# Kernel optimization log

Measured on AMD Instinct MI355X. Metric: run time of the kernel, lower is better.

Reference implementation:

```python
import jax, jax.numpy as jnp
from jax import lax
import numpy as np

D_MODEL = 1024
BATCH = 2
SEQ = 8192
DEPTH = 1
DEC_BATCH = 128
DEC_SEQ = 8
PAST_LEN = 2048
PAGE_SIZE = 128

H_FOX = 8
DH_FOX = 64
FOX_BLOCK = 128
FOX_BIAS_CENTER = 2.0
H_GLA = 4
DK_GLA = 64
DV_GLA = 128
GLA_GATE_RANK = 16
GLA_TAU = 16.0
GLA_CHUNK = 64
N_MEM = 256
H_MEM = 4
DH_MEM = D_MODEL // H_MEM
N_KEYS = 128
N_EXPERTS = N_KEYS * N_KEYS
H_PEER = 8
D_KEY = 256
PEER_TOPK = 16
PEER_BLOCK = 256

EPS = 1e-6
NEG_INF = -1e30
FOX_W = H_FOX * DH_FOX
GLA_KW = H_GLA * DK_GLA
GLA_VW = H_GLA * DV_GLA
MIX_W = FOX_W + GLA_VW
IN_SIZES = (FOX_W, FOX_W, FOX_W, H_FOX, GLA_KW, GLA_KW, GLA_VW, GLA_GATE_RANK, GLA_VW)
D_IN = sum(IN_SIZES)


def rmsnorm(x, g):
    xf = x.astype(jnp.float32)
    y = xf * lax.rsqrt(jnp.mean(xf * xf, axis=-1, keepdims=True) + EPS)
    return (y * g.astype(jnp.float32)).astype(x.dtype)


def mixer_inputs(h, w_in, b_fox_f, w_gla_gate2, b_gla_gate):
    B, L, _ = h.shape
    splits = [int(s) for s in np.cumsum(IN_SIZES)[:-1]]
    fq, fk, fv, ff, gq, gk, gv, gg, gr = jnp.split(h @ w_in, splits, axis=-1)
    fq = fq.reshape(B, L, H_FOX, DH_FOX)
    fk = fk.reshape(B, L, H_FOX, DH_FOX)
    fv = fv.reshape(B, L, H_FOX, DH_FOX)
    logf = jax.nn.log_sigmoid((ff + b_fox_f).astype(jnp.float32))
    gq = gq.reshape(B, L, H_GLA, DK_GLA) * (DK_GLA ** -0.5)
    gk = gk.reshape(B, L, H_GLA, DK_GLA)
    gv = gv.reshape(B, L, H_GLA, DV_GLA)
    z = (gg @ w_gla_gate2 + b_gla_gate).astype(jnp.float32)
    log_a = (jax.nn.log_sigmoid(z) / GLA_TAU).reshape(B, L, H_GLA, DK_GLA)
    return fq, fk, fv, logf, gq, gk, gv, log_a, gr


def fox_prompt(q, k, v, logf):
    B, L, H, Dh = q.shape
    scale = Dh ** -0.5
    c_t = jnp.cumsum(logf, axis=1).transpose(0, 2, 1)
    nb = L // FOX_BLOCK
    qb = q.reshape(B, nb, FOX_BLOCK, H, Dh).transpose(1, 0, 2, 3, 4)
    cb = c_t.reshape(B, H, nb, FOX_BLOCK).transpose(2, 0, 1, 3)
    starts = jnp.arange(nb, dtype=jnp.int32) * FOX_BLOCK
    k_pos = jnp.arange(L, dtype=jnp.int32)

    def block(args):
        qi, ci, s0 = args
        s = jnp.einsum('bqhd,bkhd->bhqk', qi, k).astype(jnp.float32) * scale
        s = s + ci[..., :, None] - c_t[:, :, None, :]
        q_pos = s0 + jnp.arange(FOX_BLOCK, dtype=jnp.int32)
        s = jnp.where(k_pos[None, :] <= q_pos[:, None], s, NEG_INF)
        p = jax.nn.softmax(s, axis=-1).astype(v.dtype)
        return jnp.einsum('bhqk,bkhd->bqhd', p, v)

    o = lax.map(block, (qb, cb, starts))
    return o.transpose(1, 0, 2, 3, 4).reshape(B, L, H * Dh)


def fox_sample(q, k, v, logf, k_past, v_past, logf_past):
    B, L, H, Dh = q.shape
    P = k_past.shape[1]
    scale = Dh ** -0.5
    c_past = jnp.cumsum(logf_past.astype(jnp.float32), axis=1).transpose(0, 2, 1)
    c_new = c_past[:, :, -1:] + jnp.cumsum(logf, axis=1).transpose(0, 2, 1)
    s_past = jnp.einsum('bqhd,bkhd->bhqk', q, k_past).astype(jnp.float32) * scale
    s_past = s_past + c_new[..., :, None] - c_past[:, :, None, :]
    s_new = jnp.einsum('bqhd,bkhd->bhqk', q, k).astype(jnp.float32) * scale
    s_new = s_new + c_new[..., :, None] - c_new[:, :, None, :]
    s_new = jnp.where(jnp.tril(jnp.ones((L, L), dtype=bool)), s_new, NEG_INF)
    p = jax.nn.softmax(jnp.concatenate([s_past, s_new], axis=-1), axis=-1).astype(v.dtype)
    o = jnp.einsum('bhqk,bkhd->bqhd', p[..., :P], v_past) + jnp.einsum('bhqk,bkhd->bqhd', p[..., P:], v)
    return o.reshape(B, L, H * Dh)


def gla_chunk_size(L):
    return GLA_CHUNK if L % GLA_CHUNK == 0 else L


def gla_chunked(q, k, v, log_a, s0, chunk):
    B, L, H, dk = q.shape
    dv = v.shape[-1]
    n = L // chunk

    def blk(t):
        return t.astype(jnp.float32).reshape(B, n, chunk, H, t.shape[-1]).transpose(0, 3, 1, 2, 4)

    q, k, v, la = blk(q), blk(k), blk(v), blk(log_a)
    b = jnp.cumsum(la, axis=3)
    b_last = b[:, :, :, -1:, :]
    q_dec = q * jnp.exp(b)
    att = jnp.einsum('bhncd,bhnsd->bhncs', q_dec, k * jnp.exp(-b))
    att = jnp.where(jnp.tril(jnp.ones((chunk, chunk), dtype=bool)), att, 0.0)
    o_intra = jnp.einsum('bhncs,bhnse->bhnce', att, v)
    chunk_kv = jnp.einsum('bhnsd,bhnse->nbhde', k * jnp.exp(b_last - b), v)
    decay = jnp.exp(b_last[:, :, :, 0, :]).transpose(2, 0, 1, 3)

    def step(S, inp):
        dec, kv = inp
        return dec[..., None] * S + kv, S

    s_final, s_prev = lax.scan(step, s0.astype(jnp.float32), (decay, chunk_kv))
    o_inter = jnp.einsum('bhncd,nbhde->bhnce', q_dec, s_prev)
    o = (o_intra + o_inter).transpose(0, 2, 3, 1, 4).reshape(B, L, H, dv)
    return o, s_final


def mix_out(fox_o, gla_o, gr, g_gla_out, w_out):
    B, L = fox_o.shape[:2]
    gla_n = rmsnorm(gla_o, g_gla_out.reshape(H_GLA, DV_GLA)).reshape(B, L, GLA_VW)
    gla_n = gla_n * jax.nn.silu(gr.astype(jnp.float32))
    merged = jnp.concatenate([fox_o, gla_n.astype(fox_o.dtype)], axis=-1)
    return merged @ w_out


def memory_kv(mem, g_mem, w_mem_k, w_mem_v):
    B, M, _ = mem.shape
    m = rmsnorm(mem, g_mem)
    return (m @ w_mem_k).reshape(B, M, H_MEM, DH_MEM), (m @ w_mem_v).reshape(B, M, H_MEM, DH_MEM)


def cross_attn(h, mk, mv, w_q, w_o):
    B, L, _ = h.shape
    q = (h @ w_q).reshape(B, L, H_MEM, DH_MEM)
    s = jnp.einsum('blhd,bmhd->bhlm', q, mk).astype(jnp.float32) * (DH_MEM ** -0.5)
    p = jax.nn.softmax(s, axis=-1).astype(mv.dtype)
    o = jnp.einsum('bhlm,bmhd->blhd', p, mv).reshape(B, L, H_MEM * DH_MEM)
    return o @ w_o


def peer_ffn(h, w_q, subkeys, u, v):
    shp = h.shape
    hf = h.reshape(-1, shp[-1])
    T = hf.shape[0]
    pad = (-T) % PEER_BLOCK
    hp = jnp.pad(hf, ((0, pad), (0, 0))).reshape(-1, PEER_BLOCK, shp[-1])

    def block(hb):
        q = (hb @ w_q).reshape(PEER_BLOCK, H_PEER, 2, D_KEY // 2)
        s1 = jnp.einsum('thd,kd->thk', q[:, :, 0], subkeys[0]).astype(jnp.float32)
        s2 = jnp.einsum('thd,kd->thk', q[:, :, 1], subkeys[1]).astype(jnp.float32)
        v1, i1 = lax.top_k(s1, PEER_TOPK)
        v2, i2 = lax.top_k(s2, PEER_TOPK)
        cand = (v1[..., :, None] + v2[..., None, :]).reshape(PEER_BLOCK, H_PEER, PEER_TOPK * PEER_TOPK)
        sc, ci = lax.top_k(cand, PEER_TOPK)
        e = (jnp.take_along_axis(i1, ci // PEER_TOPK, axis=-1) * N_KEYS
             + jnp.take_along_axis(i2, ci % PEER_TOPK, axis=-1))
        g = jax.nn.softmax(sc, axis=-1)
        a = jax.nn.gelu(jnp.einsum('thkd,td->thk', u[e], hb).astype(jnp.float32))
        w = (g * a).astype(hb.dtype)
        return jnp.einsum('thk,thkd->td', w, v[e])

    out = lax.map(block, hp).reshape(-1, shp[-1])[:T]
    return out.reshape(shp)


def setup_inputs(seed: int = 0) -> dict:
    key = jax.random.key(seed)
    ks = iter(jax.random.split(key, 32))

    def nrm(shape, scale):
        return jax.random.normal(next(ks), shape, jnp.float32) * scale

    def gain(shape):
        return 1.0 + nrm(shape, 0.02)

    n_pages = PAST_LEN // PAGE_SIZE
    n_pool = (DEC_BATCH * n_pages * 5) // 4
    x_prompt = nrm((BATCH, SEQ, D_MODEL), 1.0)
    x_sample = nrm((DEC_BATCH, DEC_SEQ, D_MODEL), 1.0)
    cache_fox_k = nrm((DEPTH, n_pool, PAGE_SIZE, H_FOX, DH_FOX), 1.0)
    cache_fox_v = nrm((DEPTH, n_pool, PAGE_SIZE, H_FOX, DH_FOX), 1.0)
    cache_fox_logf = jax.nn.log_sigmoid(FOX_BIAS_CENTER + nrm((DEPTH, n_pool, PAGE_SIZE, H_FOX), 1.0))
    state_gla = nrm((DEPTH, DEC_BATCH, H_GLA, DK_GLA, DV_GLA), 1.0)
    cache_mem_k = nrm((DEPTH, DEC_BATCH, N_MEM, H_MEM, DH_MEM), 1.0)
    cache_mem_v = nrm((DEPTH, DEC_BATCH, N_MEM, H_MEM, DH_MEM), 1.0)
    page_table = jax.random.permutation(next(ks), n_pool)[:DEC_BATCH * n_pages]
    page_table = page_table.reshape(DEC_BATCH, n_pages).astype(jnp.int32)
    mem_prompt = nrm((BATCH, N_MEM, D_MODEL), 1.0)
    return {
        'x_prompt': x_prompt,
        'x_sample': x_sample,
        'cache_fox_k': cache_fox_k,
        'cache_fox_v': cache_fox_v,
        'cache_fox_logf': cache_fox_logf,
        'state_gla': state_gla,
        'cache_mem_k': cache_mem_k,
        'cache_mem_v': cache_mem_v,
        'page_table': page_table,
        'mem_prompt': mem_prompt,
        'g_mix': gain((DEPTH, D_MODEL)),
        'w_in': nrm((DEPTH, D_MODEL, D_IN), D_MODEL ** -0.5),
        'b_fox_f': FOX_BIAS_CENTER + nrm((DEPTH, H_FOX), 0.1),
        'w_gla_gate2': nrm((DEPTH, GLA_GATE_RANK, GLA_KW), GLA_GATE_RANK ** -0.5),
        'b_gla_gate': nrm((DEPTH, GLA_KW), 0.1),
        'g_gla_out': gain((DEPTH, GLA_VW)),
        'w_out': nrm((DEPTH, MIX_W, D_MODEL), MIX_W ** -0.5),
        'g_cross': gain((DEPTH, D_MODEL)),
        'g_mem': gain((DEPTH, D_MODEL)),
        'w_mem_k': nrm((DEPTH, D_MODEL, H_MEM * DH_MEM), D_MODEL ** -0.5),
        'w_mem_v': nrm((DEPTH, D_MODEL, H_MEM * DH_MEM), D_MODEL ** -0.5),
        'w_cross_q': nrm((DEPTH, D_MODEL, H_MEM * DH_MEM), D_MODEL ** -0.5),
        'w_cross_o': nrm((DEPTH, H_MEM * DH_MEM, D_MODEL), D_MODEL ** -0.5),
        'g_ffn': gain((DEPTH, D_MODEL)),
        'peer_w_q': nrm((DEPTH, D_MODEL, H_PEER * D_KEY), D_MODEL ** -0.5),
        'peer_subkeys': nrm((DEPTH, 2, N_KEYS, D_KEY // 2), (D_KEY // 2) ** -0.5),
        'peer_u': nrm((DEPTH, N_EXPERTS, D_MODEL), D_MODEL ** -0.5),
        'peer_v': nrm((DEPTH, N_EXPERTS, D_MODEL), D_MODEL ** -0.5),
        'g_final': gain((D_MODEL,)),
    }


def reference(x_prompt, x_sample, cache_fox_k, cache_fox_v, cache_fox_logf, state_gla,
              cache_mem_k, cache_mem_v, page_table, mem_prompt, g_mix, w_in, b_fox_f,
              w_gla_gate2, b_gla_gate, g_gla_out, w_out, g_cross, g_mem, w_mem_k, w_mem_v,
              w_cross_q, w_cross_o, g_ffn, peer_w_q, peer_subkeys, peer_u, peer_v, g_final):
    xp, xs = x_prompt, x_sample
    Bp, Lp = xp.shape[:2]
    Bs, Ls = xs.shape[:2]
    fk_p, fv_p, fl_p, gs_p, mk_p, mv_p = [], [], [], [], [], []
    fk_s, fv_s, fl_s, gs_s = [], [], [], []
# ... rest of the reference not shown
```

## Files before the change

kernel.hip:

```cpp
#define PH_MAX 13
#include <hip/hip_runtime.h>
#include <cstdio>
#include <cstdint>

namespace pg8 {
#define PG8_LAS __attribute__((address_space(3)))
typedef unsigned short bf16_t;
typedef short bf16x8 __attribute__((ext_vector_type(8)));
typedef float f32x4 __attribute__((ext_vector_type(4)));
typedef unsigned u32x4 __attribute__((ext_vector_type(4)));
typedef unsigned u32x2 __attribute__((ext_vector_type(2)));
constexpr int BM = 256, BK = 64, HALF = 128, HTB = HALF * BK * 2  , STAGE_BYTES = 8 * HTB, NXCD = 8, WGM = 8;

__host__ __device__ __forceinline__ int lds_byte(int r, int c) { const int st = (r >> 4) * 2 + (c >> 5), rr = r & 15, cc = c & 31, ob = rr * 64 + cc * 2; return st * 1024 + (ob ^ (((ob >> 9) & 1) << 5)); }
__host__ __device__ __forceinline__ void stage_rc(int b, int& R, int& C) { const int st = b / 1024, sb = b % 1024, swz = sb ^ (((sb >> 9) & 1) << 5); R = (st >> 1) * 16 + swz / 64; C = (st & 1) * 32 + (swz % 64) / 2; }

struct Unit { int pm, pn; };
struct Gemm { const bf16_t* A; const bf16_t* Bt; int lda, ldb, K; };

struct StaticOrder {
    int nM, nN, nwg, G, c;
    __host__ __device__ void init(int M, int N, int G_, int c_) { nM = M / BM; nN = N / BM; nwg = nM * nN; G = G_; c = c_; }
    __host__ __device__ bool next(int i, Unit& u) const {
        const long L = (long)i * G + c; if (L >= nwg) return false;
// ... 1000 lines not shown
        const float* Kb = (const float*)a.in[I_CFK] + (((size_t)pg * PAGE + hf * 64) * 8 + h) * 64; const float* Vb = (const float*)a.in[I_CFV] + (((size_t)pg * PAGE + hf * 64) * 8 + h) * 64;
        dec_chunk<64, 4, 0>(w, qa, Kb, Vb, 512, (const float*)(ws + WS_SUF) + (size_t)(bs * 8 + h) * PASTL + p * PAGE + hf * 64, __builtin_bit_cast(float, __builtin_amdgcn_ds_bpermute(p << 2, __builtin_bit_cast(int, spx))), PL, ln); }
#else
#pragma unroll 1
    for (int pp = 1; pp >= 0; --pp) { const int p = F.wave * 2 + pp; const int pg = __builtin_amdgcn_readfirstlane(pt[bs * NPAGES + p]);
        const float* Kb = (const float*)a.in[I_CFK] + ((size_t)pg * PAGE * 8 + h) * 64; const float* Vb = (const float*)a.in[I_CFV] + ((size_t)pg * PAGE * 8 + h) * 64;
        dec_page_fox(w, qa, Kb, Vb, (const float*)(ws + WS_SUF) + (size_t)(bs * 8 + h) * PASTL + p * PAGE, __builtin_bit_cast(float, __builtin_amdgcn_ds_bpermute(p << 2, __builtin_bit_cast(int, spx))), PL, ln); }
#endif
    dec_park<64>(w, CB + F.wave * WSTR, ln);
    __syncthreads();
    dec_combine<64>(F.wave * 64 + ln, CB, (bf16*)(ws + WS_MERGED) + (size_t)(TP + bs * LS) * DM + h * 64, DM);
    __syncthreads();
}
__device__ __forceinline__ void cross_sample_unit(const Frame& F, const Args& a, int u) {
    unsigned char* ws = a.ws; const int bs = u >> 2, h = u & 3;
    LAS float* PL = (LAS float*)F.lds + F.wave * DEC_PL; LAS float* CB = (LAS float*)F.lds + 8 * DEC_PL; constexpr int WSTR = 16 + 8 * 256;
    bf16x8 qa[8]; dec_load_q<256>(qa, (const bf16*)(ws + WS_QC) + (size_t)(TP + bs * LS) * DM + h * 256, DM, F.lane);
    DecW<256> w; dec_init(w);
    const float* Kb = (const float*)a.in[I_CMK] + ((size_t)(bs * 256 + F.wave * 32) * 4 + h) * 256; const float* Vb = (const float*)a.in[I_CMV] + ((size_t)(bs * 256 + F.wave * 32) * 4 + h) * 256;
#pragma unroll 1
    for (int c = 0; c < 2; ++c) dec_chunk<256, 1, 0>(w, qa, Kb + (size_t)c * 16 * 1024, Vb + (size_t)c * 16 * 1024, 1024, nullptr, 0.f, PL, F.lane);
    dec_park<256>(w, CB + F.wave * WSTR, F.lane);
    __syncthreads();
    dec_combine<256>(F.tid, CB, (bf16*)(ws + WS_OC) + (size_t)(TP + bs * LS) * DM + h * 256, DM);
    __syncthreads();
}


__device__ __forceinline__ void gla_g3_unit(const Frame& F, const Args& a, int u) {
    unsigned char* ws = a.ws;
    const int b = u >> 9, h = (u >> 7) & 3, n = u & 127; const int row0 = b * SEQ + n * 64;
    LAS float* QDT = (LAS float*)F.lds; LAS float* KIT = QDT + 4352; LAS float* LA = KIT + 4352; LAS float* ATT = LA; LAS float* VS = LA + 4352; LAS float* SP = VS + 8192;
#pragma unroll
    for (int i = 0; i < 16; ++i) { const int e = F.tid + NTHR * i; VS[e] = ((const float*)(ws + WS_GV))[(size_t)(row0 + (e >> 7)) * 512 + h * 128 + (e & 127)];
        SP[e] = ((const float*)(ws + WS_GKV))[((size_t)((b * 4 + h) * 128 + n) * 64) * 128 + e]; }
#pragma unroll
    for (int i = 0; i < 8; ++i) { const int e = F.tid + NTHR * i, t = e >> 6, dk = e & 63; const size_t gi = (size_t)(row0 + t) * 256 + h * 64 + dk;
        const float bb = ((const float*)(ws + WS_BB))[gi];
        QDT[dk * 68 + t] = ((const float*)(ws + WS_GQ))[gi] * __expf(bb); KIT[dk * 68 + t] = ((const float*)(ws + WS_GK))[gi] * __expf(-bb); }
    __syncthreads();
    {
        const int tp = F.tid & 31, sq = F.tid >> 5; float acc[2][4];
#pragma unroll
        for (int i = 0; i < 2; ++i)
#pragma unroll
            for (int j = 0; j < 4; ++j) acc[i][j] = 0.f;
        if (4 * sq <= 2 * tp + 1) {
#pragma unroll 8
            for (int dk = 0; dk < 64; ++dk) { const f32x2 q2 = *(const LAS f32x2*)(QDT + dk * 68 + 2 * tp); const f32x4 k4 = *(const LAS f32x4*)(KIT + dk * 68 + 4 * sq);
#pragma unroll
                for (int j = 0; j < 4; ++j) { acc[0][j] += q2.x * k4[j]; acc[1][j] += q2.y * k4[j]; } }
        }
#pragma unroll
        for (int j = 0; j < 4; ++j) { const int s = 4 * sq + j; f32x2 o; o.x = (s <= 2 * tp) ? acc[0][j] : 0.f; o.y = (s <= 2 * tp + 1) ? acc[1][j] : 0.f; *(LAS f32x2*)(ATT + s * 68 + 2 * tp) = o; }
    }
    __syncthreads();
    {
        const int dvq = F.tid & 31, tq = F.tid >> 5; float acc[4][4];
#pragma unroll
        for (int i = 0; i < 4; ++i)
#pragma unroll
            for (int j = 0; j < 4; ++j) acc[i][j] = 0.f;
#pragma unroll 8
        for (int s = 0; s < 64; ++s) { const f32x4 v4 = *(const LAS f32x4*)(VS + s * 128 + 4 * dvq), a4 = *(const LAS f32x4*)(ATT + s * 68 + 4 * tq);
#pragma unroll
            for (int i = 0; i < 4; ++i)
#pragma unroll
                for (int j = 0; j < 4; ++j) acc[i][j] += a4[i] * v4[j]; }
#pragma unroll 8
        for (int dk = 0; dk < 64; ++dk) { const f32x4 v4 = *(const LAS f32x4*)(SP + dk * 128 + 4 * dvq), a4 = *(const LAS f32x4*)(QDT + dk * 68 + 4 * tq);
#pragma unroll
            for (int i = 0; i < 4; ++i)
#pragma unroll
                for (int j = 0; j < 4; ++j) acc[i][j] += a4[i] * v4[j]; }
        __syncthreads();
#pragma unroll
        for (int i = 0; i < 4; ++i) *(LAS f32x4*)(VS + (4 * tq + i) * 128 + 4 * dvq) = (f32x4){acc[i][0], acc[i][1], acc[i][2], acc[i][3]};
    }
    __syncthreads();
#pragma unroll
    for (int rr = 0; rr < 8; ++rr) { const int t = F.wave * 8 + rr; const float v0 = VS[t * 128 + F.lane], v1 = VS[t * 128 + 64 + F.lane];
        const float r = rsqrtf(wave_sum(v0 * v0 + v1 * v1) * (1.f / 128.f) + EPS);
        const float* ggo = (const float*)a.in[I_GGO] + h * 128; const float* gr = (const float*)(ws + WS_GR) + (size_t)(row0 + t) * 512 + h * 128;
        bf16* mo = (bf16*)(ws + WS_MERGED) + (size_t)(row0 + t) * DM + 512 + h * 128;
        mo[F.lane] = (bf16)f2bf(v0 * r * ggo[F.lane] * silu(gr[F.lane])); mo[64 + F.lane] = (bf16)f2bf(v1 * r * ggo[64 + F.lane] * silu(gr[64 + F.lane])); }
    __syncthreads();
}

struct EpiSoftmaxP {
    static constexpr bool PERM = false, AFTER_DRAIN = true;
    const LAS unsigned long long* argp;
    __device__ __forceinline__ void fused(f32x4 (&acc)[2][2][4][2], const Unit&, int wr, int wc, int fr, int fq, PG8_LAS unsigned char* lds, int wid, int lane) const {
        LAS float* PM = (LAS float*)lds; LAS float* PS = PM + 1024;
        const int ub = (int)blockIdx.x; const int ldp = DM;
        bf16* P = (bf16*)((unsigned char*)ld_ptr(argp + N_INPUTS + 1) + WS_PC) + ((size_t)((ub >> 7) & 1) * SEQ + (ub & 31) * 256) * DM + ((ub >> 5) & 3) * 256;
        { int t2 = lane_id(); asm volatile("" : "+v"(t2)); fr = t2 & 15; fq = (t2 >> 4) & 3; }
#pragma unroll
        for (int ai = 0; ai < 2; ++ai)
#pragma unroll
            for (int m = 0; m < 4; ++m) { float mx = -INFINITY;
#pragma unroll
                for (int bj = 0; bj < 2; ++bj)
#pragma unroll
                    for (int n = 0; n < 2; ++n) { const f32x4 x = acc[ai][bj][m][n]; mx = fmaxf(mx, fmaxf(fmaxf(x[0], x[1]), fmaxf(x[2], x[3]))); }
                mx = fmaxf(mx, __shfl_xor(mx, 16)); mx = fmaxf(mx, __shfl_xor(mx, 32));
                if (fq == 0) PM[(ai * 128 + wr * 64 + m * 16 + fr) * 4 + wc] = mx; }
        asm volatile("s_waitcnt lgkmcnt(0)" ::: "memory"); __builtin_amdgcn_s_barrier(); asm volatile("" ::: "memory");
#pragma unroll
        for (int ai = 0; ai < 2; ++ai)
#pragma unroll
            for (int m = 0; m < 4; ++m) { const int r = ai * 128 + wr * 64 + m * 16 + fr; const f32x4 pm = *(const LAS f32x4*)(PM + r * 4);
                const float M = fmaxf(fmaxf(pm[0], pm[1]), fmaxf(pm[2], pm[3])); float s = 0.f;
#pragma unroll
                for (int bj = 0; bj < 2; ++bj)
#pragma unroll
                    for (int n = 0; n < 2; ++n) { f32x4 x = acc[ai][bj][m][n]; x[0] = fexp2(x[0] - M); x[1] = fexp2(x[1] - M); x[2] = fexp2(x[2] - M); x[3] = fexp2(x[3] - M); acc[ai][bj][m][n] = x; s += (x[0] + x[1]) + (x[2] + x[3]); }
                s += __shfl_xor(s, 16); s += __shfl_xor(s, 32);
                if (fq == 0) PS[r * 4 + wc] = s; }
        asm volatile("s_waitcnt lgkmcnt(0)" ::: "memory"); __builtin_amdgcn_s_barrier(); asm volatile("" ::: "memory");
#pragma unroll
        for (int ai = 0; ai < 2; ++ai)
#pragma unroll
            for (int m = 0; m < 4; ++m) { const int r = ai * 128 + wr * 64 + m * 16 + fr; const f32x4 ps = *(const LAS f32x4*)(PS + r * 4); const float inv = 1.f / ((ps[0] + ps[1]) + (ps[2] + ps[3]));
#pragma unroll
                for (int bj = 0; bj < 2; ++bj)
#pragma unroll
                    for (int n = 0; n < 2; ++n) { const f32x4 x = acc[ai][bj][m][n]; v2u o; o.x = pg8::cvt_pk_bf16(x[0] * inv, x[1] * inv); o.y = pg8::cvt_pk_bf16(x[2] * inv, x[3] * inv);
                        *(v2u*)(P + (size_t)r * ldp + bj * 128 + wc * 32 + n * 16 + fq * 4) = o; } }
        asm volatile("s_waitcnt lgkmcnt(0)" ::: "memory"); __builtin_amdgcn_s_barrier(); asm volatile("" ::: "memory");
    }
};

__device__ __forceinline__ void rms_rows_phase(const Frame& F, const float* X, const float* g, bf16* H) {
    const int gw = F.vcu * NWAVES + F.wave, NGW = F.G * NWAVES;
    for (int m = gw; m < TA; m += NGW) rms_row_bf16(X + (size_t)m * DM, g, H + (size_t)m * DM, F.lane);
}

__device__ __forceinline__ unsigned f2sort(float f) { const unsigned u = __builtin_bit_cast(unsigned, f); return u ^ ((u >> 31) ? 0xFFFFFFFFu : 0x80000000u); }
__device__ __forceinline__ float sort2f(unsigned s) { const unsigned u = s ^ ((s >> 31) ? 0x80000000u : 0xFFFFFFFFu); return __builtin_bit_cast(float, u); }
__device__ __forceinline__ float gelu_tanh(float x) { const float y = 0.7978845608028654f * (x + 0.044715f * x * x * x); const float e = __expf(2.f * y); return 0.5f * x * (1.f + (1.f - 2.f / (e + 1.f))); }
__device__ __forceinline__ unsigned gmax16(unsigned v) {
#pragma unroll
    for (int o = 1; o < 16; o <<= 1) { const unsigned t = (unsigned)__shfl_xor((int)v, o); v = v > t ? v : t; }
    return v;
}
typedef __bf16 bf16x2_t __attribute__((ext_vector_type(2)));
__device__ __forceinline__ float dot2bf(unsigned a, unsigned b, float c) {
#if __has_builtin(__builtin_amdgcn_fdot2_f32_bf16)
    return __builtin_amdgcn_fdot2_f32_bf16(__builtin_bit_cast(bf16x2_t, a), __builtin_bit_cast(bf16x2_t, b), c, false);
#else
    return c + bflo(a) * bflo(b) + bfhi(a) * bfhi(b);
#endif
}
__device__ __forceinline__ void peer_token(const Frame& F, const Args& a, int row, LAS unsigned* TOPS, int ci0, int cj0, int ci1, int cj1, int ci2, int cj2, int ci3, int cj3, bool cv3) {
    unsigned char* ws = a.ws; const int lane = F.lane, grp = lane >> 4, j16 = lane & 15;
    const float* sc = (const float*)(ws + WS_SC) + (size_t)row * 2048;
#pragma unroll 1
    for (int bt = 0; bt < 4; ++bt) {
        const f32x4 x0 = *(const f32x4*)(sc + (bt * 4 + grp) * 128 + 8 * j16), x1 = *(const f32x4*)(sc + (bt * 4 + grp) * 128 + 8 * j16 + 4);
        unsigned k[8]; const float xs[8] = {x0.x, x0.y, x0.z, x0.w, x1.x, x1.y, x1.z, x1.w};
#pragma unroll
        for (int e = 0; e < 8; ++e) k[e] = (f2sort(xs[e]) & ~127u) | (unsigned)(127 - (8 * j16 + e));
        unsigned mine = 0u;
#pragma unroll 1
        for (int r = 0; r < 16; ++r) {
            unsigned m = k[0];
#pragma unroll
            for (int e = 1; e < 8; ++e) m = m > k[e] ? m : k[e];
            m = gmax16(m);
            if (j16 == r) mine = m;
#pragma unroll
            for (int e = 0; e < 8; ++e) k[e] = (k[e] == m) ? 0u : k[e];
        }
        TOPS[(bt * 4 + grp) * 16 + j16] = mine;
    }
    int ex[2]; float gx[2], sux[2];
#pragma unroll
    for (int ps = 0; ps < 2; ++ps) {
        const int hd = ps * 4 + grp; const LAS unsigned* T1 = TOPS + (2 * hd) * 16; const LAS unsigned* T2 = T1 + 16;
        unsigned k[4];
        { const float s0 = sort2f(T1[ci0] & ~127u) + sort2f(T2[cj0] & ~127u), s1 = sort2f(T1[ci1] & ~127u) + sort2f(T2[cj1] & ~127u),
                      s2 = sort2f(T1[ci2] & ~127u) + sort2f(T2[cj2] & ~127u), s3 = sort2f(T1[ci3] & ~127u) + sort2f(T2[cj3] & ~127u);
          k[0] = (f2sort(s0) & ~127u) | (unsigned)(127 - j16); k[1] = (f2sort(s1) & ~127u) | (unsigned)(127 - (j16 + 16)); k[2] = (f2sort(s2) & ~127u) | (unsigned)(127 - (j16 + 32));
          k[3] = cv3 ? ((f2sort(s3) & ~127u) | (unsigned)(127 - (j16 + 48))) : 0u; }
        unsigned mine = 0u;
#pragma unroll 1
        for (int r = 0; r < 16; ++r) {
            unsigned m = k[0] > k[1] ? k[0] : k[1]; const unsigned m2 = k[2] > k[3] ? k[2] : k[3]; m = m > m2 ? m : m2;
            m = gmax16(m);
            if (j16 == r) mine = m;
#pragma unroll
            for (int e = 0; e < 4; ++e) k[e] = (k[e] == m) ? 0u : k[e];
        }
        const int c = 127 - (int)(mine & 127u);
        int ci, cj;
        if (c < 16) { ci = 0; cj = c; } else if (c < 24) { ci = 1; cj = c - 16; } else if (c < 29) { ci = 2; cj = c - 24; } else if (c < 33) { ci = 3; cj = c - 29; }
        else if (c < 36) { ci = 4; cj = c - 33; } else if (c < 38) { ci = 5; cj = c - 36; } else if (c < 40) { ci = 6; cj = c - 38; } else if (c < 42) { ci = 7; cj = c - 40; } else { ci = c - 34; cj = 0; }
        const int i1 = 127 - (int)(T1[ci] & 127u), i2 = 127 - (int)(T2[cj] & 127u);
        ex[ps] = i1 * 128 + i2;
        const float sv = sort2f(mine & ~127u); const float s0 = __shfl(sv, lane & 48);
        float ee = __expf(sv - s0); float es = ee;
#pragma unroll
        for (int o = 1; o < 16; o <<= 1) es += __shfl_xor(es, o);
        const float* rsc = (const float*)(ws + WS_MISC);
        sux[ps] = rsc[ex[ps]]; gx[ps] = ee / es * rsc[16384 + ex[ps]];
    }
    {
        unsigned k0 = ((unsigned)ex[0] << 7) | (unsigned)lane, k1 = ((unsigned)ex[1] << 7) | (unsigned)(64 + lane);
#pragma unroll
        for (int k = 2; k <= 128; k <<= 1) {
#pragma unroll
            for (int j = k >> 1; j > 0; j >>= 1) {
                if (j == 64) { const unsigned lo = k0 < k1 ? k0 : k1, hi = k0 < k1 ? k1 : k0; k0 = lo; k1 = hi; }
                else {
                    const unsigned p0 = (unsigned)__shfl_xor((int)k0, j), p1 = (unsigned)__shfl_xor((int)k1, j);
                    const bool low = (lane & j) == 0; const bool asc0 = (lane & k) == 0, asc1 = ((64 + lane) & k) == 0;
                    const unsigned mn0 = k0 < p0 ? k0 : p0, mx0 = k0 < p0 ? p0 : k0, mn1 = k1 < p1 ? k1 : p1, mx1 = k1 < p1 ? p1 : k1;
                    k0 = (low == asc0) ? mn0 : mx0; k1 = (low == asc1) ? mn1 : mx1;
                }
            }
        }
        const int o0 = (int)(k0 & 127u), o1 = (int)(k1 & 127u);
        const float g0a = __shfl(gx[0], o0 & 63), g0b = __shfl(gx[1], o0 & 63), g1a = __shfl(gx[0], o1 & 63), g1b = __shfl(gx[1], o1 & 63);
        const float s0a = __shfl(sux[0], o0 & 63), s0b = __shfl(sux[1], o0 & 63), s1a = __shfl(sux[0], o1 & 63), s1b = __shfl(sux[1], o1 & 63);
        gx[0] = (o0 & 64) ? g0b : g0a; gx[1] = (o1 & 64) ? g1b : g1a; sux[0] = (o0 & 64) ? s0b : s0a; sux[1] = (o1 & 64) ? s1b : s1a;
        ex[0] = (int)(k0 >> 7); ex[1] = (int)(k1 >> 7);
    }
    const float rstd2 = rsqrtf(((const float*)(ws + WS_SS))[TA + row] * (1.f / 1024.f) + EPS);
    float hf[16];
    { const v4u* hp = (const v4u*)((const bf16*)(ws + WS_HB) + (size_t)row * DM + 16 * lane); const v4u h0 = hp[0], h1 = hp[1];
#pragma unroll
      for (int q = 0; q < 4; ++q) { hf[2 * q] = bflo(h0[q]); hf[2 * q + 1] = bfhi(h0[q]); hf[8 + 2 * q] = bflo(h1[q]); hf[8 + 2 * q + 1] = bfhi(h1[q]); } }
    float oacc[16];
#pragma unroll
    for (int i = 0; i < 16; ++i) oacc[i] = 0.f;
    const unsigned char* U = ws + WS_U16; const unsigned char* V = ws + WS_V16;
    v4u ub[8], vb[8];
#pragma unroll
    for (int i = 0; i < 8; ++i) { const int e = __builtin_amdgcn_readlane(ex[0], i); ub[i] = *(const v4u*)(U + (size_t)e * DM + 16 * lane); }
#pragma unroll 1
    for (int g8 = 0; g8 < 16; ++g8) {
        const int kb = g8 * 8; const int exs = (kb < 64) ? ex[0] : ex[1]; const float gxs = (kb < 64) ? gx[0] : gx[1]; const float sus = (kb < 64) ? sux[0] : sux[1];
#pragma unroll
        for (int i = 0; i < 8; ++i) { const int e = __builtin_amdgcn_readlane(exs, (kb & 63) + i); vb[i] = *(const v4u*)(V + (size_t)e * DM + 16 * lane); }
        float av[8];
#pragma unroll
        for (int i = 0; i < 8; ++i) { float s = 0.f;
#pragma unroll
            for (int q = 0; q < 4; ++q) { const f32x2 lo = __builtin_amdgcn_cvt_pk_f32_fp8((int)ub[i][q], false), hi = __builtin_amdgcn_cvt_pk_f32_fp8((int)ub[i][q], true);
                s += lo.x * hf[4 * q]; s += lo.y * hf[4 * q + 1]; s += hi.x * hf[4 * q + 2]; s += hi.y * hf[4 * q + 3]; }
            av[i] = s; }
        const bool b5 = lane & 32, b4 = lane & 16, b3 = lane & 8;
        float bq[4], cq[2], dq;
#pragma unroll
        for (int i = 0; i < 4; ++i) bq[i] = (b5 ? av[4 + i] : av[i]) + __shfl_xor(b5 ? av[i] : av[4 + i], 32);
#pragma unroll
        for (int i = 0; i < 2; ++i) cq[i] = (b4 ? bq[2 + i] : bq[i]) + __shfl_xor(b4 ? bq[i] : bq[2 + i], 16);
        dq = (b3 ? cq[1] : cq[0]) + __shfl_xor(b3 ? cq[0] : cq[1], 8);
        dq += __shfl_xor(dq, 4); dq += __shfl_xor(dq, 2); dq += __shfl_xor(dq, 1);
        const int src = (kb & 63) + (lane >> 3);
#if defined(PROBE_NOPEER)
        const float wmine = 0.f * __shfl(gxs, src) * gelu_tanh(dq * __shfl(sus, src));
#else
        const float wmine = __shfl(gxs, src) * gelu_tanh(dq * __shfl(sus, src) * rstd2);
#endif
        if (g8 < 15) { const int kn = kb + 8; const int exn = (kn < 64) ? ex[0] : ex[1];
#pragma unroll
            for (int i = 0; i < 8; ++i) { const int e = __builtin_amdgcn_readlane(exn, (kn & 63) + i); ub[i] = *(const v4u*)(U + (size_t)e * DM + 16 * lane); } }
#pragma unroll
        for (int i = 0; i < 8; ++i) { const float w = __builtin_bit_cast(float, __builtin_amdgcn_readlane(__builtin_bit_cast(int, wmine), 8 * i));
#pragma unroll
            for (int q = 0; q < 4; ++q) { const f32x2 lo = __builtin_amdgcn_cvt_pk_f32_fp8((int)vb[i][q], false), hi = __builtin_amdgcn_cvt_pk_f32_fp8((int)vb[i][q], true);
                oacc[4 * q] += w * lo.x; oacc[4 * q + 1] += w * lo.y; oacc[4 * q + 2] += w * hi.x; oacc[4 * q + 3] += w * hi.y; } }
    }
    const f32x4* x2 = (const f32x4*)((const float*)(ws + WS_X2) + (size_t)row * DM + 16 * lane);
    f32x4 xv[4]; float ss = 0.f;
#pragma unroll
    for (int q = 0; q < 4; ++q) { xv[q] = x2[q]; xv[q].x += oacc[4 * q]; xv[q].y += oacc[4 * q + 1]; xv[q].z += oacc[4 * q + 2]; xv[q].w += oacc[4 * q + 3]; ss += (xv[q].x * xv[q].x + xv[q].y * xv[q].y) + (xv[q].z * xv[q].z + xv[q].w * xv[q].w); }
    const float r = rsqrtf(wave_sum(ss) * (1.f / DM) + EPS);
    const f32x4* gf = (const f32x4*)((const float*)a.in[I_GFIN] + 16 * lane);
    f32x4* y = (f32x4*)((row < TP ? a.out + O_YP + (size_t)row * DM : a.out + O_YS + (size_t)(row - TP) * DM) + 16 * lane);
#pragma unroll
    for (int q = 0; q < 4; ++q) { const f32x4 g4 = gf[q]; f32x4 o; o.x = xv[q].x * r * g4.x; o.y = xv[q].y * r * g4.y; o.z = xv[q].z * r * g4.z; o.w = xv[q].w * r * g4.w; y[q] = o; }
}
__device__ __forceinline__ void cand_ij(int c, int& ci, int& cj) {
    if (c < 16) { ci = 0; cj = c; } else if (c < 24) { ci = 1; cj = c - 16; } else if (c < 29) { ci = 2; cj = c - 24; } else if (c < 33) { ci = 3; cj = c - 29; }
    else if (c < 36) { ci = 4; cj = c - 33; } else if (c < 38) { ci = 5; cj = c - 36; } else if (c < 40) { ci = 6; cj = c - 38; } else if (c < 42) { ci = 7; cj = c - 40; } else if (c < 50) { ci = c - 34; cj = 0; } else { ci = 0; cj = 0; }
}
__device__ __forceinline__ void peer_phase(const Frame& F, const Args& a) {
    LAS unsigned* TOPS = (LAS unsigned*)F.lds + F.wave * 256;
    const int j16 = F.lane & 15; int ci0, cj0, ci1, cj1, ci2, cj2, ci3, cj3;
    cand_ij(j16, ci0, cj0); cand_ij(j16 + 16, ci1, cj1); cand_ij(j16 + 32, ci2, cj2); cand_ij(j16 + 48, ci3, cj3);
    const bool cv3 = (j16 + 48) < 50;
    const int gw = F.vcu * NWAVES + F.wave, NGW = F.G * NWAVES;
#pragma unroll 1
    for (int row = gw; row < TA; row += NGW) peer_token(F, a, row, TOPS, ci0, cj0, ci1, cj1, ci2, cj2, ci3, cj3, cv3);
}


template <class EpiS>
__device__ __forceinline__ void skinny_tile(const Frame& F, const bf16* A, int lda, const bf16* Bt, int ldb, int tm, int tn, const EpiS& E) {
    const int lane = F.lane, r32 = lane & 31, hi = lane >> 5, w = F.wave;
    const bf16* ap = A + (size_t)(tm * 64 + r32) * lda + w * 128 + 8 * hi;
    const bf16* bp = Bt + (size_t)(tn * 64 + r32) * ldb + w * 128 + 8 * hi;
    v4u af[2][8], bfr[2][8];
#pragma unroll
    for (int ks = 0; ks < 8; ++ks) {
        af[0][ks] = *(const v4u*)(ap + ks * 16); af[1][ks] = *(const v4u*)(ap + (size_t)32 * lda + ks * 16);
        bfr[0][ks] = *(const v4u*)(bp + ks * 16); bfr[1][ks] = *(const v4u*)(bp + (size_t)32 * ldb + ks * 16); }
    f32x16 acc[2][2];
#pragma unroll
    for (int i = 0; i < 2; ++i)
#pragma unroll
        for (int j = 0; j < 2; ++j) acc[i][j] = f32x16{};
#pragma unroll
    for (int ks = 0; ks < 8; ++ks)
#pragma unroll
        for (int i = 0; i < 2; ++i)
#pragma unroll
            for (int j = 0; j < 2; ++j) acc[i][j] = __builtin_amdgcn_mfma_f32_32x32x16_bf16(__builtin_bit_cast(bf16x8, af[i][ks]), __builtin_bit_cast(bf16x8, bfr[j][ks]), acc[i][j], 0, 0, 0);
    LAS float* PS = (LAS float*)F.lds + w * 4096;
#pragma unroll
    for (int i = 0; i < 2; ++i)
#pragma unroll
        for (int j = 0; j < 2; ++j)
#pragma unroll
            for (int r = 0; r < 16; ++r) PS[(32 * i + crow(r, hi)) * 64 + 32 * j + r32] = acc[i][j][r];
    __syncthreads();
    {
        const int row = F.tid >> 3, c8 = (F.tid & 7) * 8; const LAS float* P0 = (const LAS float*)F.lds + row * 64 + c8;
        f32x4 s0 = *(const LAS f32x4*)P0, s1 = *(const LAS f32x4*)(P0 + 4);
#pragma unroll
        for (int ww = 1; ww < 8; ++ww) { s0 += *(const LAS f32x4*)(P0 + ww * 4096); s1 += *(const LAS f32x4*)(P0 + ww * 4096 + 4); }
        float v[8] = {s0.x, s0.y, s0.z, s0.w, s1.x, s1.y, s1.z, s1.w};
        E(tm * 64 + row, tn * 64 + c8, v, F.tid);
    }
    __syncthreads();
}
struct EpiSk {
    float* d32; int ld32; bf16* d16; int ld16; float sc16;
    const float* res; int ldr;
    const float* gcol; float* ssq; const float* rsq;
    __device__ __forceinline__ void operator()(int row, int col, float (&v)[8], int tid) const {
        if (rsq) { const float rs = rsqrtf(rsq[row] * (1.f / 1024.f) + EPS);
#pragma unroll
            for (int i = 0; i < 8; ++i) v[i] *= rs; }
        if (res) { const f32x4 a = *(const f32x4*)(res + (size_t)row * ldr + col), b = *(const f32x4*)(res + (size_t)row * ldr + col + 4);
            v[0] += a.x; v[1] += a.y; v[2] += a.z; v[3] += a.w; v[4] += b.x; v[5] += b.y; v[6] += b.z; v[7] += b.w; }
        if (d32) { *(f32x4*)(d32 + (size_t)row * ld32 + col) = (f32x4){v[0], v[1], v[2], v[3]}; *(f32x4*)(d32 + (size_t)row * ld32 + col + 4) = (f32x4){v[4], v[5], v[6], v[7]}; }
        if (ssq) { float ss = 0.f;
#pragma unroll
            for (int i = 0; i < 8; ++i) ss += v[i] * v[i];
            ss += __shfl_xor(ss, 1); ss += __shfl_xor(ss, 2); ss += __shfl_xor(ss, 4);
            if ((tid & 7) == 0) atomicAdd(ssq + row, ss); }
        if (d16) { float w8[8];
#pragma unroll
            for (int i = 0; i < 8; ++i) w8[i] = v[i];
            if (gcol) { const f32x4 a = *(const f32x4*)(gcol + col), b = *(const f32x4*)(gcol + col + 4); w8[0] *= a.x; w8[1] *= a.y; w8[2] *= a.z; w8[3] *= a.w; w8[4] *= b.x; w8[5] *= b.y; w8[6] *= b.z; w8[7] *= b.w; }
            v4u o; o.x = pg8::cvt_pk_bf16(w8[0] * sc16, w8[1] * sc16); o.y = pg8::cvt_pk_bf16(w8[2] * sc16, w8[3] * sc16); o.z = pg8::cvt_pk_bf16(w8[4] * sc16, w8[5] * sc16); o.w = pg8::cvt_pk_bf16(w8[6] * sc16, w8[7] * sc16);
            *(v4u*)(d16 + (size_t)row * ld16 + col) = o; }
    }
};


#ifndef PH_MAX
#define PH_MAX 99
#endif
__global__ void __launch_bounds__(NTHR, 2) mega_fwd(Args args) {
    extern __shared__ __attribute__((aligned(16))) unsigned char lds_raw[];
    Frame F;
    F.lds = (LAS unsigned char*)lds_raw;
    F.wave = __builtin_amdgcn_readfirstlane((int)threadIdx.x >> 6); F.lane = lane_id(); F.tid = F.wave * 64 + F.lane;
    F.G = gridDim.x; { const int bx = blockIdx.x; F.vcu = (F.G % 8 == 0) ? (bx % 8) * (F.G / 8) + bx / 8 : bx; }
    volatile LAS unsigned* MISC = (volatile LAS unsigned*)(F.lds + MISC_OFF);
    LAS unsigned long long* ARGP = (LAS unsigned long long*)(F.lds + ARGS_OFF);
    for (int u = F.tid; u < (LDS_BYTES - LDSCTL_OFF) / 4; u += NTHR) ((LAS unsigned*)(F.lds + LDSCTL_OFF))[u] = 0u;
    __syncthreads();
    if (F.tid == 0) {
        ARGP[0] = (unsigned long long)args.in[0];
        ARGP[1] = (unsigned long long)args.in[1];
        ARGP[2] = (unsigned long long)args.in[2];
        ARGP[3] = (unsigned long long)args.in[3];
        ARGP[4] = (unsigned long long)args.in[4];
        ARGP[5] = (unsigned long long)args.in[5];
        ARGP[6] = (unsigned long long)args.in[6];
        ARGP[7] = (unsigned long long)args.in[7];
        ARGP[8] = (unsigned long long)args.in[8];
        ARGP[9] = (unsigned long long)args.in[9];
        ARGP[10] = (unsigned long long)args.in[10];
        ARGP[11] = (unsigned long long)args.in[11];
        ARGP[12] = (unsigned long long)args.in[12];
        ARGP[13] = (unsigned long long)args.in[13];
        ARGP[14] = (unsigned long long)args.in[14];
        ARGP[15] = (unsigned long long)args.in[15];
        ARGP[16] = (unsigned long long)args.in[16];
        ARGP[17] = (unsigned long long)args.in[17];
        ARGP[18] = (unsigned long long)args.in[18];
        ARGP[19] = (unsigned long long)args.in[19];
        ARGP[20] = (unsigned long long)args.in[20];
        ARGP[21] = (unsigned long long)args.in[21];
        ARGP[22] = (unsigned long long)args.in[22];
        ARGP[23] = (unsigned long long)args.in[23];
        ARGP[24] = (unsigned long long)args.in[24];
        ARGP[25] = (unsigned long long)args.in[25];
        ARGP[26] = (unsigned long long)args.in[26];
        ARGP[27] = (unsigned long long)args.in[27];
        ARGP[28] = (unsigned long long)args.in[28];
        ARGP[N_INPUTS] = (unsigned long long)args.out; ARGP[N_INPUTS + 1] = (unsigned long long)args.ws;
    }
    __syncthreads();
    { const XcdBarrier bar0 = xcd_barrier_post((unsigned*)((gu32*)(args.ws + WS_CTL) + CW_BAR), MISC + 8, F.wave); if (F.tid == 0) MISC[10] = bar0.x; }
    __syncthreads();
#define GRID_BAR() do { XcdBarrier bar_; bar_.bar = (unsigned*)((gu32*)((unsigned char*)ld_ptr(ARGP + N_INPUTS + 1) + WS_CTL) + CW_BAR); bar_.x = MISC[10]; bar_.st = MISC + 8; bar_.wave = F.wave; xcd_barrier(bar_); } while (0)
#define PHASE_ARGS const Args A = load_args(ARGP); unsigned char* const ws = A.ws; float* const out = A.out; (void)ws; (void)out; { int l_ = lane_id(); asm volatile("" : "+v"(l_)); F.lane = l_; F.tid = F.wave * 64 + l_; }

    { PHASE_ARGS;
    p0_prologue(F, A);
    }
    GRID_BAR();
#if defined(PROBE_BAR8)
    GRID_BAR(); GRID_BAR(); GRID_BAR(); GRID_BAR(); GRID_BAR(); GRID_BAR(); GRID_BAR(); GRID_BAR();
#endif
#if PH_MAX >= 1
    { PHASE_ARGS;
    {
        pg8::Gemm g{(const bf16*)(ws + WS_HB), (const bf16*)(ws + WS_WIN), DM, DM, DM};
        pg8::StaticOrder S; S.init(TA, N_IN, F.G, (int)blockIdx.x);
        EpiInProj E{out, ws, (const float*)A.in[I_BFF]};
        pg8::gemm_phase(F.lds, g, S, E, F.wave);
    }
    {
        const int off = (TA / 256) * (N_IN / 256) % F.G;
        pg8::Gemm g{(const bf16*)(ws + WS_MB), (const bf16*)(ws + WS_WMK), DM, DM, DM};
        pg8::StaticOrder S; S.init(512, DM, F.G, ((int)blockIdx.x + F.G - off) % F.G);
        EpiGen E{out + O_MKP, DM, (bf16*)(ws + WS_MK16), DM, 1.f, nullptr, nullptr, 0, 0, nullptr, nullptr, nullptr};
        pg8::gemm_phase(F.lds, g, S, E, F.wave);
    }
    {
        const int off = ((TA / 256) * (N_IN / 256) + 8) % F.G;
        pg8::Gemm g{(const bf16*)(ws + WS_MB), (const bf16*)(ws + WS_WMV), DM, DM, DM};
        pg8::StaticOrder S; S.init(512, DM, F.G, ((int)blockIdx.x + F.G - off) % F.G);
        EpiGen E{out + O_MVP, DM, nullptr, 0, 1.f, nullptr, nullptr, 0, 0, nullptr, nullptr, nullptr};
        pg8::gemm_phase(F.lds, g, S, E, F.wave);
    }
    {
        const int off = ((TA / 256) * (N_IN / 256) + 16) % F.G;
        pg8::Gemm g{(const bf16*)(ws + WS_WMV), (const bf16*)(ws + WS_MB), DM, DM, DM};
        pg8::StaticOrder S; S.init(DM, 512, F.G, ((int)blockIdx.x + F.G - off) % F.G);
        EpiGen E{nullptr, 0, (bf16*)(ws + WS_MVT16), 512, 1.f, nullptr, nullptr, 0, 0, nullptr, nullptr, nullptr};
        pg8::gemm_phase(F.lds, g, S, E, F.wave);
    }
    }
    GRID_BAR();
#endif
#if PH_MAX >= 2
    asm volatile("; ===PHASE 2===");
    { PHASE_ARGS;
    {
        const int gw = F.vcu * NWAVES + F.wave, NGW = F.G * NWAVES;
        for (int it = gw; it < 512; it += NGW) fox_norms_item(F, (const bf16*)(ws + WS_QF), (const bf16*)(ws + WS_KF), out + O_LFP, (float*)(ws + WS_MISC + MiB), (float*)(ws + WS_KBIAS), (float*)(ws + WS_MISC + MiB + 65536), it);
        for (int it = gw; it < NB_S * NPAGES; it += NGW) fox_suffix_item(F, (const float*)A.in[I_CFL], (const int*)A.in[I_PT], (float*)(ws + WS_SUF), (float*)(ws + WS_MISC + 2 * MiB), it);
        for (int u = F.vcu; u < 1024; u += F.G) gla_g1_unit(F, A, u);
        for (int u = F.vcu; u < 512; u += F.G) gla_sample_unit(F, A, u);
    }
    }
    GRID_BAR();
#endif
#if PH_MAX >= 3
    asm volatile("; ===PHASE 3===");
    { PHASE_ARGS;
    gla_scan(F, A);
    __syncthreads();
    for (int i = F.vcu; i < 256; i += F.G) { const int bh = i >> 4, s = i & 15;
        fox_attn_unit(F, (const bf16*)(ws + WS_QF), (const bf16*)(ws + WS_KF), (const bf16*)(ws + WS_VF), (const float*)(ws + WS_KBIAS), (const float*)(ws + WS_MISC + MiB + 65536), (const float*)(ws + WS_MISC + MiB), (bf16*)(ws + WS_MERGED), bh >> 3, bh & 7, s);
        fox_attn_unit(F, (const bf16*)(ws + WS_QF), (const bf16*)(ws + WS_KF), (const bf16*)(ws + WS_VF), (const float*)(ws + WS_KBIAS), (const float*)(ws + WS_MISC + MiB + 65536), (const float*)(ws + WS_MISC + MiB), (bf16*)(ws + WS_MERGED), bh >> 3, bh & 7, 31 - s); }
    for (int u = F.vcu; u < 1024; u += F.G) fox_sample_unit(F, A, u);
    }
    GRID_BAR();
#endif
#if PH_MAX >= 4
    asm volatile("; ===PHASE 4===");
    { PHASE_ARGS;
    for (int u = F.vcu; u < 1024; u += F.G) gla_g3_unit(F, A, u);
    }
    GRID_BAR();
#endif
#if PH_MAX >= 5
    asm volatile("; ===PHASE 5===");
    { PHASE_ARGS;
    {
        pg8::Gemm g{(const bf16*)(ws + WS_MERGED), (const bf16*)(ws + WS_WOUT), DM, DM, DM};
        pg8::StaticOrder S; S.init(TP, DM, F.G, (int)blockIdx.x);
        EpiGen E{(float*)(ws + WS_X1), DM, (bf16*)(ws + WS_HB), DM, 1.f, (const float*)A.in[I_XP], (const float*)A.in[I_XS], TP, DM, (const float*)A.in[I_GCROSS], (float*)(ws + WS_SS), nullptr};
        pg8::gemm_phase(F.lds, g, S, E, F.wave);
        __syncthreads();
        EpiSk Es{(float*)(ws + WS_X1) + (size_t)TP * DM, DM, (bf16*)(ws + WS_HB) + (size_t)TP * DM, DM, 1.f, (const float*)A.in[I_XS], DM, (const float*)A.in[I_GCROSS], (float*)(ws + WS_SS) + TP, nullptr};
        for (int t = F.vcu; t < 256; t += F.G) skinny_tile(F, (const bf16*)(ws + WS_MERGED) + (size_t)TP * DM, DM, (const bf16*)(ws + WS_WOUT), DM, t >> 4, t & 15, Es);
    }
    }
    GRID_BAR();
#endif
#if PH_MAX >= 7
    asm volatile("; ===PHASE 7===");
    { PHASE_ARGS;
    {
        pg8::Gemm g{(const bf16*)(ws + WS_HB), (const bf16*)(ws + WS_WCQ), DM, DM, DM};
        pg8::StaticOrder S; S.init(TP, DM, F.G, (int)blockIdx.x);
        EpiGen E{nullptr, 0, (bf16*)(ws + WS_QC), DM, C2C, nullptr, nullptr, 0, 0, nullptr, nullptr, (const float*)(ws + WS_SS)};
        pg8::gemm_phase(F.lds, g, S, E, F.wave);
        __syncthreads();
        EpiSk Es{nullptr, 0, (bf16*)(ws + WS_QC) + (size_t)TP * DM, DM, C2C, nullptr, 0, nullptr, nullptr, (const float*)(ws + WS_SS) + TP};
        for (int t = F.vcu; t < 256; t += F.G) skinny_tile(F, (const bf16*)(ws + WS_HB) + (size_t)TP * DM, DM, (const bf16*)(ws + WS_WCQ), DM, t >> 4, t & 15, Es);
    }
    }
    GRID_BAR();
#endif
#if PH_MAX >= 8
    asm volatile("; ===PHASE 8===");
    { PHASE_ARGS;
    {
        const int u = (int)blockIdx.x, b = (u >> 7) & 1, h = (u >> 5) & 3, pnl = u & 31;
        const size_t roff = ((size_t)b * SEQ + pnl * 256) * DM + h * 256;
        pg8::Gemm g{(const bf16*)(ws + WS_QC) + roff, (const bf16*)(ws + WS_MK16) + (size_t)(b * 256) * DM + h * 256, DM, DM, 256};
        pg8::SingleUnit S{u < 256 ? 1 : 0, {0, 0}};
        EpiSoftmaxP E{ARGP};
        pg8::gemm_phase(F.lds, g, S, E, F.wave);
        VM_WAIT(); __syncthreads();
        {
            pg8::Gemm g2{(const bf16*)(ws + WS_PC) + roff, (const bf16*)(ws + WS_MVT16) + (size_t)(h * 256) * 512 + b * 256, DM, 512, 256};
            EpiGen E2{nullptr, 0, (bf16*)(ws + WS_OC) + roff, DM, 1.f, nullptr, nullptr, 0, 0, nullptr, nullptr, nullptr};
            pg8::gemm_phase(F.lds, g2, S, E2, F.wave);
        }
        __syncthreads();
        for (int v = F.vcu; v < 512; v += F.G) cross_sample_unit(F, A, v);
    }
    }
    GRID_BAR();
#endif
#if PH_MAX >= 10
    asm volatile("; ===PHASE 10===");
    { PHASE_ARGS;
    {
        pg8::Gemm g{(const bf16*)(ws + WS_OC), (const bf16*)(ws + WS_WCO), DM, DM, DM};
        pg8::StaticOrder S; S.init(TP, DM, F.G, (int)blockIdx.x);
        EpiGen E{(float*)(ws + WS_X2), DM, (bf16*)(ws + WS_HB), DM, 1.f, (const float*)(ws + WS_X1), (const float*)(ws + WS_X1), TA, DM, (const float*)A.in[I_GFFN], (float*)(ws + WS_SS) + TA, nullptr};
        pg8::gemm_phase(F.lds, g, S, E, F.wave);
        __syncthreads();
        EpiSk Es{(float*)(ws + WS_X2) + (size_t)TP * DM, DM, (bf16*)(ws + WS_HB) + (size_t)TP * DM, DM, 1.f, (const float*)(ws + WS_X1) + (size_t)TP * DM, DM, (const float*)A.in[I_GFFN], (float*)(ws + WS_SS) + TA + TP, nullptr};
        for (int t = F.vcu; t < 256; t += F.G) skinny_tile(F, (const bf16*)(ws + WS_OC) + (size_t)TP * DM, DM, (const bf16*)(ws + WS_WCO), DM, t >> 4, t & 15, Es);
    }
    }
    GRID_BAR();
#endif
#if PH_MAX >= 12
    asm volatile("; ===PHASE 12===");
    { PHASE_ARGS;
    {
        pg8::Gemm g{(const bf16*)(ws + WS_HB), (const bf16*)(ws + WS_WPK), DM, DM, DM};
        pg8::StaticOrder S; S.init(TP, 2048, F.G, (int)blockIdx.x);
        EpiGen E{(float*)(ws + WS_SC), 2048, nullptr, 0, 1.f, nullptr, nullptr, 0, 0, nullptr, nullptr, (const float*)(ws + WS_SS) + TA};
        pg8::gemm_phase(F.lds, g, S, E, F.wave);
        __syncthreads();
        EpiSk Es{(float*)(ws + WS_SC) + (size_t)TP * 2048, 2048, nullptr, 0, 1.f, nullptr, 0, nullptr, nullptr, (const float*)(ws + WS_SS) + TA + TP};
        for (int t = F.vcu; t < 512; t += F.G) skinny_tile(F, (const bf16*)(ws + WS_HB) + (size_t)TP * DM, DM, (const bf16*)(ws + WS_WPK), DM, t >> 5, t & 31, Es);
    }
    }
    GRID_BAR();
#endif
#if PH_MAX >= 13
    asm volatile("; ===PHASE 13===");
    { PHASE_ARGS;
    peer_phase(F, A);
    }
#endif
#if PH_MAX < 13
    {   PHASE_ARGS;
        const int gw = F.vcu * NWAVES + F.wave, NGW = F.G * NWAVES;
        for (int m = gw; m < TA; m += NGW) {
            const float* x = m < TP ? (const float*)A.in[I_XP] + (size_t)m * DM : (const float*)A.in[I_XS] + (size_t)(m - TP) * DM;
            float* y = m < TP ? out + O_YP + (size_t)m * DM : out + O_YS + (size_t)(m - TP) * DM;
            for (int j = 0; j < 4; ++j) ((f32x4*)y)[F.lane + 64 * j] = ((const f32x4*)x)[F.lane + 64 * j];
        }
    }
#endif

}

extern "C" void kernel_launch(void* const* d_in, const int* in_sizes, int n_in, void* d_out, int out_size, void* d_ws, size_t ws_size, hipStream_t stream) {
    static int grid = 0;
    if (grid == 0) {
        if (n_in != N_INPUTS || (size_t)out_size != O_TOTAL || ws_size < WS_END) { fprintf(stderr, "kernel_launch: unexpected shapes (n_in %d out %d ws %zu)\n", n_in, out_size, ws_size); grid = -1; return; }
        int dev = 0, cus = 0, per_cu = 0;
        if (hipGetDevice(&dev) != hipSuccess || hipDeviceGetAttribute(&cus, hipDeviceAttributeMultiprocessorCount, dev) != hipSuccess) { grid = -1; return; }
        if (hipFuncSetAttribute((const void*)mega_fwd, hipFuncAttributeMaxDynamicSharedMemorySize, LDS_BYTES) != hipSuccess) { fprintf(stderr, "kernel_launch: hipFuncSetAttribute failed\n"); grid = -1; return; }
        if (hipOccupancyMaxActiveBlocksPerMultiprocessor(&per_cu, (const void*)mega_fwd, NTHR, LDS_BYTES) != hipSuccess || per_cu < 1)
            fprintf(stderr, "kernel_launch: occupancy query reports %d workgroups per CU\n", per_cu);
        (void)hipGetLastError();
        grid = cus;
        if (grid > 256) grid = 256;
    }
    if (grid < 0) return;
    if (hipMemsetAsync((char*)d_ws + WS_CTL, 0, CTL_ZERO_BYTES, stream) != hipSuccess) return;
    Args a{};
    for (int i = 0; i < N_INPUTS; ++i) a.in[i] = d_in[i];
    a.out = (float*)d_out; a.ws = (unsigned char*)d_ws;
    hipLaunchKernelGGL(mega_fwd, dim3(grid), dim3(NTHR), LDS_BYTES, stream, a);
    const hipError_t le = hipPeekAtLastError();
    if (le != hipSuccess) fprintf(stderr, "kernel_launch: launch failed: %s\n", hipGetErrorName(le));
}
```

Measured before the change: 1.728 ms.

## Store PEER scores as bf16 and split tail tokens across wave pairs

The product-key score matrix written in phase 12 and read for top-k in phase 13 is now stored as bf16 instead of fp32. This halves its write and read traffic but coarsens the values used for the top-k selection, so near-ties may resolve differently. In the PEER phase, when the leftover token count equals four per block, each leftover token is split across two waves. Each wave handles half of the 16 expert groups, and the partial outputs are combined through LDS after a block barrier, which shortens the tail wave that would otherwise run alone.

```diff
diff --git a/kernel.hip b/kernel.hip
--- a/kernel.hip
+++ b/kernel.hip
@@ -1176,13 +1176,14 @@
     return c + bflo(a) * bflo(b) + bfhi(a) * bfhi(b);
 #endif
 }
-__device__ __forceinline__ void peer_token(const Frame& F, const Args& a, int row, LAS unsigned* TOPS, int ci0, int cj0, int ci1, int cj1, int ci2, int cj2, int ci3, int cj3, bool cv3) {
+template <bool SPLIT>
+__device__ __forceinline__ void peer_token(const Frame& F, const Args& a, int row, LAS unsigned* TOPS, int ci0, int cj0, int ci1, int cj1, int ci2, int cj2, int ci3, int cj3, bool cv3, int half, LAS float* PART) {
     unsigned char* ws = a.ws; const int lane = F.lane, grp = lane >> 4, j16 = lane & 15;
-    const float* sc = (const float*)(ws + WS_SC) + (size_t)row * 2048;
+    const bf16* sc = (const bf16*)(ws + WS_SC) + (size_t)row * 2048;
 #pragma unroll 1
     for (int bt = 0; bt < 4; ++bt) {
-        const f32x4 x0 = *(const f32x4*)(sc + (bt * 4 + grp) * 128 + 8 * j16), x1 = *(const f32x4*)(sc + (bt * 4 + grp) * 128 + 8 * j16 + 4);
-        unsigned k[8]; const float xs[8] = {x0.x, x0.y, x0.z, x0.w, x1.x, x1.y, x1.z, x1.w};
+        const v4u xq = *(const v4u*)(sc + (bt * 4 + grp) * 128 + 8 * j16);
+        unsigned k[8]; const float xs[8] = {bflo(xq.x), bfhi(xq.x), bflo(xq.y), bfhi(xq.y), bflo(xq.z), bfhi(xq.z), bflo(xq.w), bfhi(xq.w)};
 #pragma unroll
         for (int e = 0; e < 8; ++e) k[e] = (f2sort(xs[e]) & ~127u) | (unsigned)(127 - (8 * j16 + e));
         unsigned mine = 0u;
@@ -1260,10 +1261,12 @@
     for (int i = 0; i < 16; ++i) oacc[i] = 0.f;
     const unsigned char* U = ws + WS_U16; const unsigned char* V = ws + WS_V16;
     v4u ub[8], vb[8];
-#pragma unroll
-    for (int i = 0; i < 8; ++i) { const int e = __builtin_amdgcn_readlane(ex[0], i); ub[i] = *(const v4u*)(U + (size_t)e * DM + 16 * lane); }
+    const int gbeg = SPLIT ? 8 * half : 0, gend = SPLIT ? 8 * half + 8 : 16;
+    { const int ex0 = (gbeg < 8) ? ex[0] : ex[1];
+#pragma unroll
+      for (int i = 0; i < 8; ++i) { const int e = __builtin_amdgcn_readlane(ex0, i); ub[i] = *(const v4u*)(U + (size_t)e * DM + 16 * lane); } }
 #pragma unroll 1
-    for (int g8 = 0; g8 < 16; ++g8) {
+    for (int g8 = gbeg; g8 < gend; ++g8) {
         const int kb = g8 * 8; const int exs = (kb < 64) ? ex[0] : ex[1]; const float gxs = (kb < 64) ? gx[0] : gx[1]; const float sus = (kb < 64) ? sux[0] : sux[1];
 #pragma unroll
         for (int i = 0; i < 8; ++i) { const int e = __builtin_amdgcn_readlane(exs, (kb & 63) + i); vb[i] = *(const v4u*)(V + (size_t)e * DM + 16 * lane); }
@@ -1288,7 +1291,7 @@
 #else
         const float wmine = __shfl(gxs, src) * gelu_tanh(dq * __shfl(sus, src) * rstd2);
 #endif
-        if (g8 < 15) { const int kn = kb + 8; const int exn = (kn < 64) ? ex[0] : ex[1];
+        if (g8 + 1 < gend) { const int kn = kb + 8; const int exn = (kn < 64) ? ex[0] : ex[1];
 #pragma unroll
             for (int i = 0; i < 8; ++i) { const int e = __builtin_amdgcn_readlane(exn, (kn & 63) + i); ub[i] = *(const v4u*)(U + (size_t)e * DM + 16 * lane); } }
 #pragma unroll
@@ -1296,6 +1299,15 @@
 #pragma unroll
             for (int q = 0; q < 4; ++q) { const f32x2 lo = __builtin_amdgcn_cvt_pk_f32_fp8((int)vb[i][q], false), hi = __builtin_amdgcn_cvt_pk_f32_fp8((int)vb[i][q], true);
                 oacc[4 * q] += w * lo.x; oacc[4 * q + 1] += w * lo.y; oacc[4 * q + 2] += w * hi.x; oacc[4 * q + 3] += w * hi.y; } }
+    }
+    if (SPLIT) {
+        if (half == 1) {
+#pragma unroll
+            for (int q = 0; q < 4; ++q) *(LAS f32x4*)(PART + 16 * lane + 4 * q) = (f32x4){oacc[4 * q], oacc[4 * q + 1], oacc[4 * q + 2], oacc[4 * q + 3]}; }
+        __syncthreads();
+        if (half == 1) return;
+#pragma unroll
+        for (int q = 0; q < 4; ++q) { const f32x4 p = *(const LAS f32x4*)(PART + 16 * lane + 4 * q); oacc[4 * q] += p.x; oacc[4 * q + 1] += p.y; oacc[4 * q + 2] += p.z; oacc[4 * q + 3] += p.w; }
     }
     const f32x4* x2 = (const f32x4*)((const float*)(ws + WS_X2) + (size_t)row * DM + 16 * lane);
     f32x4 xv[4]; float ss = 0.f;
@@ -1317,8 +1329,15 @@
     cand_ij(j16, ci0, cj0); cand_ij(j16 + 16, ci1, cj1); cand_ij(j16 + 32, ci2, cj2); cand_ij(j16 + 48, ci3, cj3);
     const bool cv3 = (j16 + 48) < 50;
     const int gw = F.vcu * NWAVES + F.wave, NGW = F.G * NWAVES;
+    const int nfull = TA / NGW, rem = TA - nfull * NGW;
 #pragma unroll 1
-    for (int row = gw; row < TA; row += NGW) peer_token(F, a, row, TOPS, ci0, cj0, ci1, cj1, ci2, cj2, ci3, cj3, cv3);
+    for (int i = 0; i < nfull; ++i) peer_token<false>(F, a, gw + i * NGW, TOPS, ci0, cj0, ci1, cj1, ci2, cj2, ci3, cj3, cv3, 0, nullptr);
+    if (rem == 4 * F.G) {
+        __syncthreads();
+        peer_token<true>(F, a, nfull * NGW + F.vcu * 4 + (F.wave >> 1), TOPS, ci0, cj0, ci1, cj1, ci2, cj2, ci3, cj3, cv3, F.wave & 1, (LAS float*)F.lds + 8 * 256 + (F.wave >> 1) * 1024);
+    } else {
+        const int row = gw + nfull * NGW; if (row < TA) peer_token<false>(F, a, row, TOPS, ci0, cj0, ci1, cj1, ci2, cj2, ci3, cj3, cv3, 0, nullptr);
+    }
 }
 
 
@@ -1582,10 +1601,10 @@
     {
         pg8::Gemm g{(const bf16*)(ws + WS_HB), (const bf16*)(ws + WS_WPK), DM, DM, DM};
         pg8::StaticOrder S; S.init(TP, 2048, F.G, (int)blockIdx.x);
-        EpiGen E{(float*)(ws + WS_SC), 2048, nullptr, 0, 1.f, nullptr, nullptr, 0, 0, nullptr, nullptr, (const float*)(ws + WS_SS) + TA};
+        EpiGen E{nullptr, 0, (bf16*)(ws + WS_SC), 2048, 1.f, nullptr, nullptr, 0, 0, nullptr, nullptr, (const float*)(ws + WS_SS) + TA};
         pg8::gemm_phase(F.lds, g, S, E, F.wave);
         __syncthreads();
-        EpiSk Es{(float*)(ws + WS_SC) + (size_t)TP * 2048, 2048, nullptr, 0, 1.f, nullptr, 0, nullptr, nullptr, (const float*)(ws + WS_SS) + TA + TP};
+        EpiSk Es{nullptr, 0, (bf16*)(ws + WS_SC) + (size_t)TP * 2048, 2048, 1.f, nullptr, 0, nullptr, nullptr, (const float*)(ws + WS_SS) + TA + TP};
         for (int t = F.vcu; t < 512; t += F.G) skinny_tile(F, (const bf16*)(ws + WS_HB) + (size_t)TP * DM, DM, (const bf16*)(ws + WS_WPK), DM, t >> 5, t & 31, Es);
     }
     }
```

After: 1.700 ms. About the same (-1.6%).
